# Optimization experiments

Hardware: AMD Instinct MI355X
Metric: run time of the kernel (lower is better)

Reference implementation:

```python
import jax, jax.numpy as jnp
from jax import lax

D_MODEL = 1024
BATCH = 8
SEQ = 4096
DEPTH = 4

GRID_W = 64
CTX_LEN = 256
N_MIXERS = 3
D_FF = 2816
EPS = 1e-6
Q_BLOCK = 128
ROPE_THETA = 10000.0
N_MOD = 9

A_HEADS = 8
A_NOPE = 128
A_ROPE = 64
A_V = 128
A_Q_RANK = 384
A_KV_RANK = 256

B_HEADS = 8
B_KV_HEADS = 2
B_HEAD_DIM = 128
B_GROUP = B_HEADS // B_KV_HEADS

C_HEADS = 16
C_HEAD_DIM = 64
C_WIN_ROWS = 8
C_WIN_COLS = 16

N_A_LAYERS = (DEPTH + 2) // 3
N_B_LAYERS = (DEPTH + 1) // 3
N_C_LAYERS = DEPTH // 3


def rmsnorm(x, g):
    xf = x.astype(jnp.float32)
    y = xf * lax.rsqrt(jnp.mean(xf * xf, axis=-1, keepdims=True) + EPS)
    return (y * g.astype(jnp.float32)).astype(x.dtype)


def axial_rope(rows, rot_dim):
    n = rot_dim // 4
    inv_freq = ROPE_THETA ** (-jnp.arange(n, dtype=jnp.float32) / n)
    t = jnp.arange(rows * GRID_W, dtype=jnp.int32)
    r = (t // GRID_W).astype(jnp.float32)
    col = (t % GRID_W).astype(jnp.float32)
    ang = jnp.concatenate([r[:, None] * inv_freq[None, :], col[:, None] * inv_freq[None, :]], axis=-1)
    return jnp.cos(ang), jnp.sin(ang)


def apply_rope(x, cos, sin):
    half = x.shape[-1] // 2
    xf = x.astype(jnp.float32)
    x1, x2 = xf[..., :half], xf[..., half:]
    cs, sn = cos[None, :, None, :], sin[None, :, None, :]
    return jnp.concatenate([x1 * cs - x2 * sn, x2 * cs + x1 * sn], axis=-1).astype(x.dtype)


def blocked_attention(q, k, v, scale):
    b, t, hk, g, dk = q.shape
    nb = t // Q_BLOCK
    qb = jnp.moveaxis(q.reshape(b, nb, Q_BLOCK, hk, g, dk), 1, 0)

    def one_block(qi):
        s = jnp.einsum('bqhgd,bshd->bhgqs', qi, k, preferred_element_type=jnp.float32) * scale
        p = jax.nn.softmax(s, axis=-1).astype(v.dtype)
        return jnp.einsum('bhgqs,bshd->bqhgd', p, v)

    o = lax.map(one_block, qb)
    return jnp.moveaxis(o, 0, 1).reshape(b, t, hk * g * v.shape[-1])


def half_ffn(x, g, shift, scale, gate, w13, w2):
    h = rmsnorm(x, g) * (1 + scale) + shift
    hg, hu = jnp.split(h @ w13, 2, axis=-1)
    return x + 0.5 * gate * ((jax.nn.silu(hg) * hu) @ w2)


def mla_qkv(h, w_in, q_norm_g, kv_norm_g, w_uq, w_ukv, rope, with_q):
    b, t, _ = h.shape
    if with_q:
        proj = h @ w_in
        c_q, rest = proj[..., :A_Q_RANK], proj[..., A_Q_RANK:]
    else:
        rest = h @ w_in[:, A_Q_RANK:]
    c_kv, k_r = rest[..., :A_KV_RANK], rest[..., A_KV_RANK:]
    kv = (rmsnorm(c_kv, kv_norm_g) @ w_ukv).reshape(b, t, A_HEADS, A_NOPE + A_V)
    k_nope, v = kv[..., :A_NOPE], kv[..., A_NOPE:]
    k_r = k_r[:, :, None, :]
    if rope is not None:
        k_r = apply_rope(k_r, *rope)
    k = jnp.concatenate([k_nope, jnp.broadcast_to(k_r, (b, t, A_HEADS, A_ROPE))], axis=-1)
    q = None
    if with_q:
        q = (rmsnorm(c_q, q_norm_g) @ w_uq).reshape(b, t, A_HEADS, A_NOPE + A_ROPE)
        if rope is not None:
            q = jnp.concatenate([q[..., :A_NOPE], apply_rope(q[..., A_NOPE:], *rope)], axis=-1)
    return q, k, v


def mixer_mla(h, hc, w_in, q_norm_g, kv_norm_g, w_uq, w_ukv, w_o, rope, ctx_out):
    scale = (A_NOPE + A_ROPE) ** -0.5
    q, k, v = mla_qkv(h, w_in, q_norm_g, kv_norm_g, w_uq, w_ukv, rope, True)
    qc, kc, vc = mla_qkv(hc, w_in, q_norm_g, kv_norm_g, w_uq, w_ukv, None, ctx_out)
    o_lat = blocked_attention(q[:, :, :, None], jnp.concatenate([kc, k], axis=1),
                              jnp.concatenate([vc, v], axis=1), scale) @ w_o
    o_ctx = None
    if ctx_out:
        o_ctx = blocked_attention(qc[:, :, :, None], kc, vc, scale) @ w_o
    return o_lat, o_ctx


def gqa_qkv(h, w_qkv, q_norm_g, k_norm_g, rope, with_q):
    b, t, _ = h.shape
    qw = B_HEADS * B_HEAD_DIM
    kw = B_KV_HEADS * B_HEAD_DIM
    if with_q:
        proj = h @ w_qkv
        q, rest = proj[..., :qw], proj[..., qw:]
    else:
        rest = h @ w_qkv[:, qw:]
    k = rmsnorm(rest[..., :kw].reshape(b, t, B_KV_HEADS, B_HEAD_DIM), k_norm_g)
    v = rest[..., kw:].reshape(b, t, B_KV_HEADS, B_HEAD_DIM)
    if rope is not None:
        k = apply_rope(k, *rope)
    if with_q:
        q = rmsnorm(q.reshape(b, t, B_HEADS, B_HEAD_DIM), q_norm_g)
        if rope is not None:
            q = apply_rope(q, *rope)
        q = q.reshape(b, t, B_KV_HEADS, B_GROUP, B_HEAD_DIM)
    else:
        q = None
    return q, k, v


def mixer_gqa(h, hc, w_qkv, q_norm_g, k_norm_g, w_o, rope, ctx_out):
    scale = B_HEAD_DIM ** -0.5
    q, k, v = gqa_qkv(h, w_qkv, q_norm_g, k_norm_g, rope, True)
    qc, kc, vc = gqa_qkv(hc, w_qkv, q_norm_g, k_norm_g, None, ctx_out)
    o_lat = blocked_attention(q, jnp.concatenate([kc, k], axis=1),
                              jnp.concatenate([vc, v], axis=1), scale) @ w_o
    o_ctx = None
    if ctx_out:
        o_ctx = blocked_attention(qc, kc, vc, scale) @ w_o
    return o_lat, o_ctx


def mixer_neighbourhood(h, hc, w_qkv, rpb, w_o, ctx_out):
    b, t, _ = h.shape
    rows = t // GRID_W
    kr = min(C_WIN_ROWS, rows)
    hd = C_HEADS * C_HEAD_DIM
    scale = C_HEAD_DIM ** -0.5
    proj = h @ w_qkv
    qg = proj[..., :hd].reshape(b, rows, GRID_W, C_HEADS, C_HEAD_DIM)
    kg = proj[..., hd:2 * hd].reshape(b, rows, GRID_W, C_HEADS, C_HEAD_DIM)
    vg = proj[..., 2 * hd:].reshape(b, rows, GRID_W, C_HEADS, C_HEAD_DIM)
    tc = hc.shape[1]
    if ctx_out:
        pc = hc @ w_qkv
        qc = pc[..., :hd].reshape(b, tc, C_HEADS, C_HEAD_DIM)
        pc = pc[..., hd:]
    else:
        pc = hc @ w_qkv[:, hd:]
    kc = pc[..., :hd].reshape(b, tc, C_HEADS, C_HEAD_DIM)
    vc = pc[..., hd:].reshape(b, tc, C_HEADS, C_HEAD_DIM)

    cols = jnp.arange(GRID_W, dtype=jnp.int32)
    col_start = jnp.clip(cols - C_WIN_COLS // 2, 0, GRID_W - C_WIN_COLS)
    col_idx = col_start[:, None] + jnp.arange(C_WIN_COLS, dtype=jnp.int32)[None, :]
    col_off = col_idx - cols[:, None] + (C_WIN_COLS - 1)

    def one_row(r):
        r0 = jnp.clip(r - kr // 2, 0, rows - kr)
        k_rows = lax.dynamic_slice_in_dim(kg, r0, kr, axis=1)
        v_rows = lax.dynamic_slice_in_dim(vg, r0, kr, axis=1)
        k_win = k_rows[:, :, col_idx]
        v_win = v_rows[:, :, col_idx]
        q_r = lax.dynamic_index_in_dim(qg, r, axis=1, keepdims=False)
        s_loc = jnp.einsum('bqhd,bkqwhd->bhqkw', q_r, k_win, preferred_element_type=jnp.float32) * scale
        row_off = r0 + jnp.arange(kr, dtype=jnp.int32) - r + (C_WIN_ROWS - 1)
        bias = rpb[:, row_off[:, None, None], col_off[None, :, :]]
        s_loc = s_loc + jnp.transpose(bias, (0, 2, 1, 3)).astype(jnp.float32)[None]
        s_ctx = jnp.einsum('bqhd,bchd->bhqc', q_r, kc, preferred_element_type=jnp.float32) * scale
        s = jnp.concatenate([s_ctx, s_loc.reshape(b, C_HEADS, GRID_W, kr * C_WIN_COLS)], axis=-1)
        p = jax.nn.softmax(s, axis=-1).astype(vg.dtype)
        p_ctx = p[..., :tc]
        p_loc = p[..., tc:].reshape(b, C_HEADS, GRID_W, kr, C_WIN_COLS)
        return (jnp.einsum('bhqc,bchd->bqhd', p_ctx, vc)
                + jnp.einsum('bhqkw,bkqwhd->bqhd', p_loc, v_win))

    o = lax.map(one_row, jnp.arange(rows, dtype=jnp.int32))
    o_lat = jnp.moveaxis(o, 0, 1).reshape(b, t, hd) @ w_o
    o_ctx = None
    if ctx_out:
        o_ctx = blocked_attention(qc[:, :, :, None], kc, vc, scale) @ w_o
    return o_lat, o_ctx


def _dense(k, shape, fan_in, gain=1.0):
    return jax.random.normal(k, shape, jnp.float32) * (gain * fan_in ** -0.5)


def _gain(k, shape):
    return 1.0 + 0.02 * jax.random.normal(k, shape, jnp.float32)


def setup_inputs(seed: int = 0) -> dict:
    key = jax.random.key(seed)
    ks = jax.random.split(key, 32)
    D = D_MODEL
    return {
        'x': jax.random.normal(ks[0], (BATCH, SEQ, D), jnp.float32),
        'c': jax.random.normal(ks[1], (BATCH, D), jnp.float32),
        'ctx': jax.random.normal(ks[2], (BATCH, CTX_LEN, D), jnp.float32),
        'c_ctx': jax.random.normal(ks[3], (D,), jnp.float32),
        'norm_g': _gain(ks[4], (DEPTH, 3, D)),
        'w_mod': _dense(ks[5], (DEPTH, D, N_MOD * D), D, 0.5),
        'b_mod': 0.02 * jax.random.normal(ks[6], (DEPTH, N_MOD * D), jnp.float32),
        'ffn1_w13': _dense(ks[7], (DEPTH, D, 2 * D_FF), D),
        'ffn1_w2': _dense(ks[8], (DEPTH, D_FF, D), D_FF),
        'ffn2_w13': _dense(ks[9], (DEPTH, D, 2 * D_FF), D),
        'ffn2_w2': _dense(ks[10], (DEPTH, D_FF, D), D_FF),
        'a_w_in': _dense(ks[11], (N_A_LAYERS, D, A_Q_RANK + A_KV_RANK + A_ROPE), D),
        'a_q_norm': _gain(ks[12], (N_A_LAYERS, A_Q_RANK)),
        'a_kv_norm': _gain(ks[13], (N_A_LAYERS, A_KV_RANK)),
        'a_w_uq': _dense(ks[14], (N_A_LAYERS, A_Q_RANK, A_HEADS * (A_NOPE + A_ROPE)), A_Q_RANK),
        'a_w_ukv': _dense(ks[15], (N_A_LAYERS, A_KV_RANK, A_HEADS * (A_NOPE + A_V)), A_KV_RANK),
        'a_w_o': _dense(ks[16], (N_A_LAYERS, A_HEADS * A_V, D), A_HEADS * A_V),
        'b_w_qkv': _dense(ks[17], (N_B_LAYERS, D, (B_HEADS + 2 * B_KV_HEADS) * B_HEAD_DIM), D),
        'b_q_norm': _gain(ks[18], (N_B_LAYERS, B_HEAD_DIM)),
        'b_k_norm': _gain(ks[19], (N_B_LAYERS, B_HEAD_DIM)),
        'b_w_o': _dense(ks[20], (N_B_LAYERS, B_HEADS * B_HEAD_DIM, D), B_HEADS * B_HEAD_DIM),
        'c_w_qkv': _dense(ks[21], (N_C_LAYERS, D, 3 * C_HEADS * C_HEAD_DIM), D),
        'c_rpb': 0.1 * jax.random.normal(ks[22], (N_C_LAYERS, C_HEADS, 2 * C_WIN_ROWS - 1, 2 * C_WIN_COLS - 1), jnp.float32),
        'c_w_o': _dense(ks[23], (N_C_LAYERS, C_HEADS * C_HEAD_DIM, D), C_HEADS * C_HEAD_DIM),
        'final_norm_g': _gain(ks[24], (D,)),
    }


def reference(x, c, ctx, c_ctx, norm_g, w_mod, b_mod, ffn1_w13, ffn1_w2, ffn2_w13, ffn2_w2,
              a_w_in, a_q_norm, a_kv_norm, a_w_uq, a_w_ukv, a_w_o,
              b_w_qkv, b_q_norm, b_k_norm, b_w_o,
              c_w_qkv, c_rpb, c_w_o, final_norm_g):
    rows = x.shape[1] // GRID_W
    rope_a = axial_rope(rows, A_ROPE)
    rope_b = axial_rope(rows, B_HEAD_DIM)
    xc = ctx
    sc = jax.nn.silu(c)[:, None, :]
    scc = jax.nn.silu(c_ctx)
    for i in range(DEPTH):
        ctx_out = i < DEPTH - 1
        m = jnp.split(sc @ w_mod[i] + b_mod[i], N_MOD, axis=-1)
        mc = jnp.split(scc @ w_mod[i] + b_mod[i], N_MOD, axis=-1)
        x = half_ffn(x, norm_g[i, 0], m[0], m[1], m[2], ffn1_w13[i], ffn1_w2[i])
        xc = half_ffn(xc, norm_g[i, 0], mc[0], mc[1], mc[2], ffn1_w13[i], ffn1_w2[i])
        h = rmsnorm(x, norm_g[i, 1]) * (1 + m[4]) + m[3]
        hc = rmsnorm(xc, norm_g[i, 1]) * (1 + mc[4]) + mc[3]
# ... rest of the reference not shown
```

## Files before the change

kernel.hip:

```cpp
#include <hip/hip_runtime.h>
#include <hip/hip_bf16.h>
#include <hip/hip_cooperative_groups.h>
#include <cstdio>
#include <cstdint>
namespace cg = cooperative_groups;
typedef unsigned short bf16_t;
constexpr int DM = 1024, NB = 8, SEQ = 4096, ML = NB * SEQ, CTXL = 256, MC = NB * CTXL, MT = ML + MC, DFF = 2816, DEPTH = 4;
constexpr float EPS = 1e-6f;
constexpr float LOG2_THETA = 13.287712379549449f;
constexpr size_t MiB = 1u << 20;
constexpr size_t WS_MOD = 1 * MiB, WS_SS = 3 * MiB, WS_GM = 5 * MiB, WS_SWUP = 6 * MiB, WS_SWPR = 8 * MiB, WS_XC = 9 * MiB, WS_W = 17 * MiB, WS_XN = 174 * MiB, WS_TMP = 242 * MiB, WS_END = 532 * MiB;
constexpr size_t T_XG2 = 188 * MiB;
constexpr size_t W_LAYER = 17301504, W_13A = 0, W_2A = 5767168, W_13B = 8650752, W_2B = 14417920;
constexpr size_t W_MX = 69206016, W_ASZ = 2949120, W_A_IN = 0, W_A_UQ = 786432, W_A_UKV = 1376256, W_A_O = 1900544;
constexpr size_t W_MXB = W_MX + 2 * W_ASZ, W_B_QKV = 0, W_B_O = 1572864;
constexpr size_t W_MXC = W_MXB + 2621440, W_C_QKV = 0, W_C_O = 3145728;
static_assert(W_MXC + 4194304 == 81920000 && WS_W + 81920000ull * 2 <= WS_XN, "weight map");
constexpr size_t T_ACT = 0;
constexpr size_t T_AQ = 0, T_ACQN = 102 * MiB, T_ACKVN = 128 * MiB, T_AKR = 146 * MiB, T_AKV = 152 * MiB, T_APROJ = 152 * MiB;
constexpr size_t T_PROJ = 0;
static_assert(WS_TMP + T_AKV + (size_t)MT * 2048 * 2 <= WS_END && WS_TMP + (size_t)MT * 3072 * 2 <= WS_END, "tmp map");
constexpr int LDS_BYTES = 147456;

struct KP { const float* in[25]; float* out; unsigned char* ws; };
// ... 421 lines not shown
#define TILEP(bc, bl, ld, j) ((const char*)((j) < u.nctx ? (bc) + (long)(j) * 64 * (ld) : (bl) + (long)((j) - u.nctx) * 64 * (ld)))
#define LDB(base, off) (*reinterpret_cast<const bf16x8*>((base) + (off)))
#define SLOAD(i, j) do { const char* kp_ = TILEP(u.k1c, u.k1l, LDK1, j); const char* vp_ = TILEP(u.vc, u.vl, LDV, j); \
    if constexpr (DK >= 128) { st[i].k0 = LDB(kp_, kof); st[i].k1 = LDB(kp_ + 32 * LDK1 * 2, kof); } \
    if constexpr (DK == 192) { const char* k2_ = TILEP(u.k2c, u.k2l, LDK2, j); st[i].k2 = LDB(k2_, k2of); } \
    if constexpr (DK == 64) { st[i].k0 = LDB(kp_, kof); } \
    if constexpr (DV == 128) { st[i].v0 = LDB(vp_, vof); st[i].v1 = LDB(vp_ + 32 * LDV * 2, vof); } \
    else { st[i].v0 = LDB(vp_, vof); } } while (0)
#define SWRITE(b, i) do { \
    if constexpr (DV == 128) { *(bf16x8*)(V_lds + (b) * VBYT + v_st<DV>(sr, sc)) = st[i].v0; *(bf16x8*)(V_lds + (b) * VBYT + v_st<DV>(32 + sr, sc)) = st[i].v1; } \
    else { *(bf16x8*)(V_lds + (b) * VBYT + v_st<DV>(sr6, sc6)) = st[i].v0; } \
    if constexpr (DK >= 128) { *(bf16x8*)(K_lds + (b) * KBYT + kswz<DK>(sr, sc * 2)) = st[i].k0; *(bf16x8*)(K_lds + (b) * KBYT + kswz<DK>(32 + sr, sc * 2)) = st[i].k1; } \
    if constexpr (DK == 192) { *(bf16x8*)(K_lds + (b) * KBYT + kswz<DK>(sr6, 256 + sc6 * 2)) = st[i].k2; } \
    if constexpr (DK == 64) { *(bf16x8*)(K_lds + (b) * KBYT + kswz<DK>(sr6, sc6 * 2)) = st[i].k0; } } while (0)
#define SWAIT() do { if constexpr (SD == 2 && NLD == 4) asm volatile("s_waitcnt vmcnt(4)" ::: "memory"); else if constexpr (SD == 2 && NLD == 2) asm volatile("s_waitcnt vmcnt(2)" ::: "memory"); \
    else asm volatile("s_waitcnt vmcnt(0)" ::: "memory"); } while (0)
#define RESC(a) do { if (__any((a) < 1.f)) { if (hi == 0) al_l[r32] = (a); asm volatile("s_waitcnt lgkmcnt(0)" ::: "memory"); \
    _Pragma("unroll") for (int d = 0; d < NO; ++d) _Pragma("unroll") for (int r = 0; r < 16; ++r) o[d][r] *= al_l[crow(r, hi)]; } } while (0)
#define MASK(P0, P1, j) do { if constexpr (MODE == 1) { if ((j) >= u.nctx) { const int krow_ = u.klo + (j) - u.nctx; const bool rowok_ = krow_ >= r0w && krow_ < r0w + 8; \
    int dr_ = krow_ - qrow + 7; dr_ = dr_ < 0 ? 0 : (dr_ > 14 ? 14 : dr_); nb_mask(P0, P1, rowok_, dr_ * 128 + 64 - qcol, cs, hi, T); } } } while (0)
  f32x16 pA0, pA1, pB0, pB1; float mnA, mnB, alA, alB; bf16x8 pa0, pa1, pa2, pa3; const int NT = u.nt;
  constexpr int SE = 0, SO = SD - 1;
  SLOAD(SE, 0); asm volatile("s_waitcnt vmcnt(0)" ::: "memory"); SWRITE(0, SE); __syncthreads();
  qkt<DK>(pA0, pA1, K_lds, qr, qlds, r32, hi); MASK(pA0, pA1, 0); partialSM(pA0, pA1, m_reg, mnA, alA, C, thr);
  SLOAD(SO, 1); if constexpr (SD == 2) { if (2 < NT) SLOAD(SE, 2); }
  SWAIT(); SWRITE(1, SO); __syncthreads();
  for (int j = 1; j + 1 < NT; j += 2) {
    SBAR(); qkt<DK>(pB0, pB1, K_lds + KBYT, qr, qlds, r32, hi); MASK(pB0, pB1, j);
    finishSM(pA0, pA1, alA, l_reg, pa0, pa1, pa2, pa3); SBAR();
    SLOAD(SO, j + SD); SBAR();
    pv_all<DV>(o, vb0, pa0, pa1, pa2, pa3); partialSM(pB0, pB1, m_reg, mnB, alB, C, thr);
    __syncthreads(); SWAIT(); SWRITE(0, SE);
    RESC(alB); __syncthreads();
    SBAR(); qkt<DK>(pA0, pA1, K_lds, qr, qlds, r32, hi); MASK(pA0, pA1, j + 1);
    finishSM(pB0, pB1, alB, l_reg, pa0, pa1, pa2, pa3); SBAR();
    if (SD == 1 || j + 3 < NT) SLOAD(SE, j + 1 + SD); SBAR();
    pv_all<DV>(o, vb0 + VBYT, pa0, pa1, pa2, pa3); partialSM(pA0, pA1, m_reg, mnA, alA, C, thr);
    __syncthreads(); SWAIT(); SWRITE(1, SO);
    RESC(alA); __syncthreads();
  }
  SBAR(); qkt<DK>(pB0, pB1, K_lds + KBYT, qr, qlds, r32, hi); MASK(pB0, pB1, NT - 1);
  finishSM(pA0, pA1, alA, l_reg, pa0, pa1, pa2, pa3); SBAR();
  pv_all<DV>(o, vb0, pa0, pa1, pa2, pa3); partialSM(pB0, pB1, m_reg, mnB, alB, C, thr);
  __syncthreads(); RESC(alB);
  finishSM(pB0, pB1, alB, l_reg, pa0, pa1, pa2, pa3); SBAR();
  pv_all<DV>(o, vb0 + VBYT, pa0, pa1, pa2, pa3);
  if (hi == 0) li_l[r32] = l_reg; asm volatile("s_waitcnt lgkmcnt(0)" ::: "memory");
  float rli[16];
#pragma unroll
  for (int r = 0; r < 16; ++r) rli[r] = __builtin_amdgcn_rcpf(li_l[crow(r, hi)]);
  bf16_t* Ow = u.o + (long)(wid * 32) * LDO;
#pragma unroll
  for (int r = 0; r < 16; ++r) { const int orow = crow(r, hi);
#pragma unroll
    for (int d0 = 0; d0 < NO; ++d0) Ow[orow * LDO + d0 * 32 + r32] = f2bf1(o[d0][r] * rli[r]); }
#undef TILEP
#undef LDB
#undef SLOAD
#undef SWRITE
#undef SWAIT
#undef RESC
#undef MASK
}
#undef SBAR
}
#ifndef EN
#define EN 127
#endif
#ifndef AEN
#define AEN 7
#endif
#ifndef REP_ATTN
#define REP_ATTN 1
#endif
#ifndef REP_UP
#define REP_UP 1
#endif
#ifndef REP_NORM
#define REP_NORM 1
#endif
#ifndef REP_PLAIN
#define REP_PLAIN 1
#endif

#define LAS __attribute__((address_space(3)))
typedef float f32x4 __attribute__((ext_vector_type(4)));
typedef unsigned u32x4v __attribute__((ext_vector_type(4)));
typedef unsigned u32x2v __attribute__((ext_vector_type(2)));

__device__ __forceinline__ unsigned f2bf(float f) { unsigned u = __builtin_bit_cast(unsigned, f); return (u + 0x7fffu + ((u >> 16) & 1u)) >> 16; }
__device__ __forceinline__ unsigned pk2(float lo, float hi) { return f2bf(lo) | (f2bf(hi) << 16); }
__device__ __forceinline__ float bf2f(unsigned short b) { return __builtin_bit_cast(float, (unsigned)b << 16); }
__device__ __forceinline__ float bflo(unsigned w) { return __builtin_bit_cast(float, w << 16); }
__device__ __forceinline__ float bfhi(unsigned w) { return __builtin_bit_cast(float, w & 0xffff0000u); }
__device__ __forceinline__ float wave_sum(float v) {
#pragma unroll
    for (int o = 1; o < 64; o <<= 1) v += __shfl_xor(v, o);
    return v;
}
#define LDS_WAIT() asm volatile("s_waitcnt lgkmcnt(0)" ::: "memory")

__device__ __forceinline__ void transpose_item(const float* W, int K, int N, bf16_t* WT, int mode, LAS float* scr, int item, int lane) {
    const int nblk = N / 32, kb = item / nblk, nb = item % nblk, k0 = 64 * kb, n0 = 32 * nb;
    int drow0 = n0;
    if (mode == 1) drow0 = n0 < DFF ? ((n0 >> 7) * 256 + (n0 & 127)) : (((n0 - DFF) >> 7) * 256 + 128 + ((n0 - DFF) & 127));
#pragma unroll 8
    for (int i = 0; i < 32; ++i) { const int kk = 2 * i + (lane >> 5); scr[kk * 33 + (lane & 31)] = W[(size_t)(k0 + kk) * N + n0 + (lane & 31)]; }
    LDS_WAIT(); asm volatile("" ::: "memory");
    const int c = lane & 7;
#pragma unroll
    for (int j = 0; j < 4; ++j) { const int n = (lane >> 3) + 8 * j; const LAS float* s = scr + (8 * c) * 33 + n;
        u32x4v o; o.x = pk2(s[0 * 33], s[1 * 33]); o.y = pk2(s[2 * 33], s[3 * 33]); o.z = pk2(s[4 * 33], s[5 * 33]); o.w = pk2(s[6 * 33], s[7 * 33]);
        *(u32x4v*)(WT + (size_t)(drow0 + n) * K + k0 + 8 * c) = o; }
    LDS_WAIT(); asm volatile("" ::: "memory");
}
__device__ __forceinline__ void cvt_job(const KP& p, bf16_t* Wb, int job, const float*& src, int& K, int& N, bf16_t*& dst, int& mode) {
    mode = 0;
    if (job < 16) { const int l = job >> 2, t = job & 3; bf16_t* lb = Wb + (size_t)l * W_LAYER;
        if (t == 0)      { src = p.in[7]  + (size_t)l * 1024 * 5632; K = 1024; N = 5632; dst = lb + W_13A; mode = 1; }
        else if (t == 1) { src = p.in[8]  + (size_t)l * 2816 * 1024; K = 2816; N = 1024; dst = lb + W_2A; }
        else if (t == 2) { src = p.in[9]  + (size_t)l * 1024 * 5632; K = 1024; N = 5632; dst = lb + W_13B; mode = 1; }
        else             { src = p.in[10] + (size_t)l * 2816 * 1024; K = 2816; N = 1024; dst = lb + W_2B; }
    } else if (job < 24) { const int a = job - 16, j = a >> 2, t = a & 3; bf16_t* mb = Wb + W_MX + (size_t)j * W_ASZ;
        if (t == 0)      { src = p.in[11] + (size_t)j * 1024 * 704;  K = 1024; N = 704;  dst = mb + W_A_IN; }
        else if (t == 1) { src = p.in[14] + (size_t)j * 384 * 1536;  K = 384;  N = 1536; dst = mb + W_A_UQ; }
        else if (t == 2) { src = p.in[15] + (size_t)j * 256 * 2048;  K = 256;  N = 2048; dst = mb + W_A_UKV; }
        else             { src = p.in[16] + (size_t)j * 1024 * 1024; K = 1024; N = 1024; dst = mb + W_A_O; }
    } else if (job == 24) { src = p.in[17]; K = 1024; N = 1536; dst = Wb + W_MXB + W_B_QKV; }
    else if (job == 25)   { src = p.in[20]; K = 1024; N = 1024; dst = Wb + W_MXB + W_B_O; }
    else if (job == 26)   { src = p.in[21]; K = 1024; N = 3072; dst = Wb + W_MXC + W_C_QKV; }
    else                  { src = p.in[23]; K = 1024; N = 1024; dst = Wb + W_MXC + W_C_O; }
}
__device__ __forceinline__ void gemv9_item(LAS float* sv, LAS float* red, const float* W, int ldw, int N, int n0, const float* bias, float* out, int ldo, int tid) {
    const int cg4 = tid & 31, ks = tid >> 5;
    const bool cv = n0 + cg4 * 4 < N;
    const float* wp = W + (size_t)(ks * 64) * ldw + n0 + cg4 * 4;
    f32x4 acc[9];
#pragma unroll
    for (int j = 0; j < 9; ++j) acc[j] = (f32x4){0.f, 0.f, 0.f, 0.f};
    if (cv) {
#pragma unroll 4
        for (int k = 0; k < 64; ++k) { const f32x4 w = *(const f32x4*)(wp + (size_t)k * ldw);
#pragma unroll
            for (int j = 0; j < 9; ++j) acc[j] += w * sv[j * 1024 + ks * 64 + k]; }
    }
#pragma unroll
    for (int j = 0; j < 9; ++j) *(LAS f32x4*)(red + (ks * 9 + j) * 128 + cg4 * 4) = acc[j];
    __syncthreads();
    for (int e = tid; e < 9 * 128; e += 512) { const int j = e >> 7, cidx = e & 127;
        if (n0 + cidx < N) { float s = bias ? bias[n0 + cidx] : 0.f;
#pragma unroll
            for (int q = 0; q < 16; ++q) s += red[(q * 9 + j) * 128 + cidx];
            out[(size_t)j * ldo + n0 + cidx] = s; } }
    __syncthreads();
}
__device__ __forceinline__ void prologue_phase(const KP& p, LAS unsigned char* lds, int tid, int lane, int wave, int G) {
    bf16_t* Wb = (bf16_t*)(p.ws + WS_W);
    {
        LAS float* sv = (LAS float*)lds;
        LAS float* red = (LAS float*)(lds + 40960);
        const float* c = p.in[1]; const float* cc = p.in[3];
        for (int e = tid; e < 9 * 1024; e += 512) { const float x = e < 8192 ? c[e] : cc[e - 8192]; sv[e] = x / (1.0f + __expf(-x)); }
        __syncthreads();
        float* MOD = (float*)(p.ws + WS_MOD);
        for (int item = blockIdx.x; item < 288; item += G) {
            const int colg = item * 128, l = colg / 9216, n0 = colg % 9216;
// ... 141 lines not shown
        bf16_t* pr = PROJ + (size_t)row * 1536;
        const bool lat = row < ML; const int t = row & 4095; const float pos = (float)(lane < 32 ? (t >> 6) : (t & 63));
        const float ang = pos * invf; const float cs = lat ? __cosf(ang) : 1.0f, sn = lat ? __sinf(ang) : 0.0f;
#pragma unroll 2
        for (int hh = 0; hh < 10; ++hh) {
            bf16_t* hp = pr + hh * 128; const float* g = hh < 8 ? gq : gk;
            const float x1 = bf2f(hp[lane]), x2 = bf2f(hp[64 + lane]);
            const float rstd = __builtin_amdgcn_rsqf(wave_sum(x1 * x1 + x2 * x2) * (1.0f / 128.0f) + EPS);
            const float y1 = x1 * rstd * g[lane], y2 = x2 * rstd * g[64 + lane];
            hp[lane] = (bf16_t)f2bf(y1 * cs - y2 * sn); hp[64 + lane] = (bf16_t)f2bf(y2 * cs + y1 * sn);
        }
    }
}

__device__ __forceinline__ void attn_phase(int kind, const KP& p, int jm, char* lds, int G) {
    unsigned char* ws = p.ws; bf16_t* XN = (bf16_t*)(ws + WS_XN);
    const int bid = blockIdx.x;
#if AEN & 1
    if (kind == 0) {
        const bf16_t* Q = (const bf16_t*)(ws + WS_TMP + T_AQ); const bf16_t* KV = (const bf16_t*)(ws + WS_TMP + T_AKV); const bf16_t* KR = (const bf16_t*)(ws + WS_TMP + T_AKR);
        const int nlat = 1024, ntot = nlat + 64;
        for (int uidx = bid; uidx < ntot; uidx += G) {
            att::AUnit u; int b, h; size_t qrow;
            if (uidx < nlat) { const int rnd = uidx / G, xcd = bid & 7, slot = bid >> 3; const int pair = rnd * 16 + xcd * 2 + (slot >> 4); b = pair >> 3; h = pair & 7; qrow = (size_t)b * SEQ + (size_t)(slot & 15) * 256; u.nt = 68; }
            else { const int c = uidx - nlat; b = c >> 3; h = c & 7; qrow = (size_t)ML + (size_t)b * CTXL; u.nt = 4; }
            const size_t crow0 = (size_t)ML + (size_t)b * CTXL, lrow0 = (size_t)b * SEQ;
            u.q = Q + qrow * 1536 + h * 192;
            u.k1c = KV + crow0 * 2048 + h * 256; u.k1l = KV + lrow0 * 2048 + h * 256;
            u.k2c = KR + crow0 * 64; u.k2l = KR + lrow0 * 64;
            u.vc = u.k1c + 128; u.vl = u.k1l + 128;
            u.o = XN + qrow * 1024 + h * 128; u.nctx = 4; u.C = 0.07216878364870322f * 1.4426950408889634f;
            u.R0 = 0; u.klo = 0; u.rpb = nullptr;
            att::attn_unit<192, 128, 0, 1, 1536, 2048, 64, 2048, 1024>(u, lds);
        }
    }
#endif
#if AEN & 2
    if (kind == 1) {
        const bf16_t* PR = (const bf16_t*)(ws + WS_TMP + T_PROJ);
        const int nlat = 1024, ntot = nlat + 64;
        for (int uidx = bid; uidx < ntot; uidx += G) {
            att::AUnit u; int b, h; size_t qrow;
            if (uidx < nlat) { const int rnd = uidx / G, xcd = bid & 7, slot = bid >> 3; const int pair = rnd * 16 + xcd * 2 + (slot >> 4); b = pair >> 3; h = pair & 7; qrow = (size_t)b * SEQ + (size_t)(slot & 15) * 256; u.nt = 68; }
            else { const int c = uidx - nlat; b = c >> 3; h = c & 7; qrow = (size_t)ML + (size_t)b * CTXL; u.nt = 4; }
            const int kvh = h >> 2;
            const size_t crow0 = (size_t)ML + (size_t)b * CTXL, lrow0 = (size_t)b * SEQ;
            u.q = PR + qrow * 1536 + h * 128;
            u.k1c = PR + crow0 * 1536 + 1024 + kvh * 128; u.k1l = PR + lrow0 * 1536 + 1024 + kvh * 128;
            u.k2c = nullptr; u.k2l = nullptr;
            u.vc = u.k1c + 256; u.vl = u.k1l + 256;
            u.o = XN + qrow * 1024 + h * 128; u.nctx = 4; u.C = 0.08838834764831845f * 1.4426950408889634f;
            u.R0 = 0; u.klo = 0; u.rpb = nullptr;
            att::attn_unit<128, 128, 0, 2, 1536, 1536, 64, 1536, 1024>(u, lds);
        }
    }
#endif
#if AEN & 4
    if (kind == 2) {
        const bf16_t* PR = (const bf16_t*)(ws + WS_TMP + T_PROJ);
        const float* rpb = p.in[22] + (size_t)jm * 16 * 15 * 31;
        const int nlat = 2048, ntot = nlat + 128;
        for (int uidx = bid; uidx < ntot; uidx += G) {
            att::AUnit u; int b, h; size_t qrow; u.R0 = 0; u.klo = 0;
            if (uidx < nlat) { const int rnd = uidx / G, xcd = bid & 7, slot = bid >> 3; const int pair = rnd * 16 + xcd * 2 + (slot >> 4); b = pair >> 4; h = pair & 15;
                const int R0 = (slot & 15) * 4; qrow = (size_t)b * SEQ + (size_t)R0 * 64;
                int klo = R0 - 4; klo = klo < 0 ? 0 : (klo > 56 ? 56 : klo);
                int khi = R0 - 1; khi = khi < 0 ? 0 : (khi > 56 ? 56 : khi); khi += 7;
                if (((khi - klo + 1) & 1) != 0) { if (khi < 63) ++khi; else --klo; }
                u.R0 = R0; u.klo = klo; u.nt = 4 + (khi - klo + 1); }
            else { const int c = uidx - nlat; b = c >> 4; h = c & 15; qrow = (size_t)ML + (size_t)b * CTXL; u.nt = 4; }
            const size_t crow0 = (size_t)ML + (size_t)b * CTXL, lrow0 = (size_t)b * SEQ + (size_t)u.klo * 64;
            u.q = PR + qrow * 3072 + h * 64;
            u.k1c = PR + crow0 * 3072 + 1024 + h * 64; u.k1l = PR + lrow0 * 3072 + 1024 + h * 64;
            u.k2c = nullptr; u.k2l = nullptr;
            u.vc = u.k1c + 1024; u.vl = u.k1l + 1024;
            u.o = XN + qrow * 1024 + h * 64; u.nctx = 4; u.C = 0.125f * 1.4426950408889634f;
            u.rpb = rpb + (size_t)h * 15 * 31;
            att::attn_unit<64, 64, 1, 2, 3072, 3072, 64, 3072, 1024>(u, lds);
        }
    }
#endif
}

enum { T_SKIP = 0, T_NORM, T_UP, T_RES, T_PLAIN, T_ELT_A1, T_ELT_A2, T_ELT_B, T_ATTN };

__global__ void __launch_bounds__(512, 2) fwd_mega(KP p, int ph_lo, int ph_hi) {
    extern __shared__ __attribute__((aligned(16))) unsigned char lds_raw[];
    cg::grid_group grid = cg::this_grid();
    LAS unsigned char* lds = (LAS unsigned char*)lds_raw;
    const int G = gridDim.x, NGW = G * 8;
    unsigned char* ws = p.ws;
    bf16_t* Wb = (bf16_t*)(ws + WS_W); bf16_t* XN = (bf16_t*)(ws + WS_XN); float* XC = (float*)(ws + WS_XC); float* MOD = (float*)(ws + WS_MOD);
    unsigned char* tmp = ws + WS_TMP;
    int phase = 0, repc = 0;
#define SEAM() do { ++phase; if (phase > ph_lo && phase < ph_hi) grid.sync(); } while (0)
#define ACTIVE() (phase >= ph_lo && phase < ph_hi)
#if EN & 64
    if (ACTIVE()) { int tl_ = threadIdx.x; asm volatile("" : "+v"(tl_)); prologue_phase(p, lds, tl_, tl_ & 63, __builtin_amdgcn_readfirstlane(tl_ >> 6), G); }
#endif
    SEAM();
    if (ACTIVE()) { int tl_ = threadIdx.x; asm volatile("" : "+v"(tl_)); pre_phase(p, lds, tl_, tl_ & 63, __builtin_amdgcn_readfirstlane(tl_ >> 6), G); }
    SEAM();
    for (int l = 0; l < DEPTH; ++l) {
        const int kind = l % 3, jm = l / 3;
        const float* modl = MOD + (size_t)l * 9 * 9216;
        bf16_t* WL = Wb + (size_t)l * W_LAYER;
        for (int s = 0; s < 13; ++s) {
            int type;
            switch (s) {
            case 1: case 11: type = T_UP; break;
            case 2: case 9: case 12: type = T_RES; break;
            case 4: type = T_PLAIN; break;
            case 5: type = kind == 0 ? T_ELT_A1 : (kind == 1 ? T_ELT_B : T_SKIP); break;
            case 6: type = kind == 0 ? T_PLAIN : T_SKIP; break;
            case 7: type = kind == 0 ? T_ELT_A2 : T_SKIP; break;
            case 8: type = T_ATTN; break;
            default: type = T_SKIP; break;
            }
            if (type == T_SKIP) continue;
            if (ACTIVE()) {
                int tl_ = threadIdx.x; asm volatile("" : "+v"(tl_)); const int lane = tl_ & 63; const int gw = blockIdx.x * 8 + __builtin_amdgcn_readfirstlane(tl_ >> 6);
                switch (type) {
#if EN & 2
                case T_UP: { const int half = s == 1 ? 0 : 1;
                    pg8::Gemm g{half ? (const bf16_t*)(tmp + T_XG2) : XN, WL + (half ? W_13B : W_13A), MT, 2 * DFF, DM}; pg8::StaticOrder S; S.init(MT, 2 * DFF, G, (int)blockIdx.x, DM, 0);
                    pg8::EpiSwiglu E{l, half};
                    pg8::gemm_phase<pg8::EpiSwiglu, pg8::StaticOrder, true, true>(lds, g, S, E); } break;
#endif
#if EN & 4
                case T_RES: { const bf16_t* gA; const bf16_t* gB; int gK;
                    if (s == 9) { gA = XN; gK = 1024; gB = kind == 0 ? Wb + W_MX + (size_t)jm * W_ASZ + W_A_O : (kind == 1 ? Wb + W_MXB + W_B_O : Wb + W_MXC + W_C_O); }
                    else { gA = (const bf16_t*)(tmp + T_ACT); gK = DFF; gB = WL + (s == 2 ? W_2A : W_2B); }
                    pg8::Gemm g{gA, gB, MT, DM, gK}; pg8::StaticOrder S; S.init(MT, DM, G, (int)blockIdx.x, gK, 0);
                    pg8::EpiRes E{l, s};
                    pg8::gemm_phase<pg8::EpiRes, pg8::StaticOrder, true, true>(lds, g, S, E); } break;
#endif
#if EN & 8
                case T_PLAIN: {
                    const int ngem = s == 6 ? 2 : 1;
                    for (int gi = 0; gi < ngem; ++gi) {
                        const bf16_t* gA; const bf16_t* gB; int gN, gK; bf16_t* gO; int ssidx = -1;
                        if (s == 4) { gA = XN; gK = 1024; ssidx = l * 3 + 1;
                            if (kind == 0)      { gB = Wb + W_MX + (size_t)jm * W_ASZ + W_A_IN; gN = 768; gO = (bf16_t*)(tmp + T_APROJ); }
                            else if (kind == 1) { gB = Wb + W_MXB + W_B_QKV; gN = 1536; gO = (bf16_t*)(tmp + T_PROJ); }
                            else                { gB = Wb + W_MXC + W_C_QKV; gN = 3072; gO = (bf16_t*)(tmp + T_PROJ); } }
                        else if (gi == 0) { gA = (const bf16_t*)(tmp + T_ACQN); gB = Wb + W_MX + (size_t)jm * W_ASZ + W_A_UQ; gN = 1536; gK = 384; gO = (bf16_t*)(tmp + T_AQ); }
                        else { gA = (const bf16_t*)(tmp + T_ACKVN); gB = Wb + W_MX + (size_t)jm * W_ASZ + W_A_UKV; gN = 2048; gK = 256; gO = (bf16_t*)(tmp + T_AKV); }
                        pg8::Gemm g{gA, gB, MT, gN, gK}; pg8::StaticOrder S; S.init(MT, gN, G, (int)blockIdx.x, gK, 0);
                        pg8::EpiBf16N E{gO, gN, ssidx, l};
                        pg8::gemm_phase<pg8::EpiBf16N, pg8::StaticOrder, true, true>(lds, g, S, E);
                        __syncthreads();
                    } } break;
#endif
#if EN & 16
                case T_ELT_A1: mla_norm_phase((const bf16_t*)(tmp + T_APROJ), p.in[12] + (size_t)jm * 384, p.in[13] + (size_t)jm * 256,
                                              (bf16_t*)(tmp + T_ACQN), (bf16_t*)(tmp + T_ACKVN), (bf16_t*)(tmp + T_AKR), gw, NGW, lane); break;
                case T_ELT_A2: mla_qrope_phase((bf16_t*)(tmp + T_AQ), gw, NGW, lane); break;
                case T_ELT_B: gqa_normrope_phase((bf16_t*)(tmp + T_PROJ), p.in[18] + (size_t)jm * 128, p.in[19] + (size_t)jm * 128, gw, NGW, lane); break;
#endif
#if EN & 32
                case T_ATTN: attn_phase(kind, p, jm, (char*)lds_raw, G); break;
#endif
                default: break;
                }
            }
            SEAM();
            { const int nrep_ = (type == T_ATTN) ? REP_ATTN : (type == T_UP) ? REP_UP : (type == T_PLAIN) ? REP_PLAIN : 1;
              if (repc + 1 < nrep_) { ++repc; --s; } else repc = 0; }
        }
    }
    if (ACTIVE()) { int tl_ = threadIdx.x; asm volatile("" : "+v"(tl_)); final_norm_phase(p.out, p.in[24], blockIdx.x * 8 + __builtin_amdgcn_readfirstlane(tl_ >> 6), NGW, tl_ & 63); }
#undef SEAM
#undef ACTIVE
}

extern "C" void kernel_launch(void* const* d_in, const int* in_sizes, int n_in, void* d_out, int out_size, void* d_ws, size_t ws_size, hipStream_t stream) {
    static int grid = 0;
    if (grid == 0) {
        if (n_in != 25 || out_size != ML * DM || ws_size < WS_END) { fprintf(stderr, "kernel_launch: unexpected shapes: n_in %d out %d ws %zu (need %zu)\n", n_in, out_size, ws_size, (size_t)WS_END); grid = -1; return; }
        int dev = 0, cus = 0, per_cu = 0;
        hipGetDevice(&dev); hipDeviceGetAttribute(&cus, hipDeviceAttributeMultiprocessorCount, dev);
        if (hipFuncSetAttribute((const void*)fwd_mega, hipFuncAttributeMaxDynamicSharedMemorySize, LDS_BYTES) != hipSuccess) { fprintf(stderr, "kernel_launch: hipFuncSetAttribute failed\n"); grid = -1; return; }
        if (hipOccupancyMaxActiveBlocksPerMultiprocessor(&per_cu, (const void*)fwd_mega, 512, LDS_BYTES) != hipSuccess || per_cu < 1) { fprintf(stderr, "kernel_launch: occupancy query says %d\n", per_cu); per_cu = 1; }
        (void)hipGetLastError();
        grid = cus;
        fprintf(stderr, "kernel_launch: grid %d (cus %d, per_cu %d)\n", grid, cus, per_cu);
    }
    if (grid < 0) return;
    KP p{};
    for (int i = 0; i < 25; ++i) p.in[i] = (const float*)d_in[i];
    p.out = (float*)d_out; p.ws = (unsigned char*)d_ws;
#ifndef N_LAUNCH_SPLIT
    int lo = 0, hi = 1 << 30;
    void* args[] = {&p, &lo, &hi};
    hipError_t e = hipLaunchCooperativeKernel((const void*)fwd_mega, dim3(grid), dim3(512), args, LDS_BYTES, stream);
    if (e != hipSuccess) fprintf(stderr, "cooperative launch failed: %s (grid %d)\n", hipGetErrorString(e), grid);
#else
    const int nph = 2 + DEPTH * 13;
    for (int ph = 0; ph < nph; ++ph) { int lo = ph, hi = ph + 1; void* args[] = {&p, &lo, &hi};
        hipError_t e = hipLaunchCooperativeKernel((const void*)fwd_mega, dim3(grid), dim3(512), args, LDS_BYTES, stream);
        if (e != hipSuccess) { fprintf(stderr, "launch %d failed: %s\n", ph, hipGetErrorString(e)); break; } }
#endif
}
```

Before: 10.39 ms.

## Replace cooperative grid.sync with hierarchical per-XCD atomic barrier

```diff
diff --git a/kernel.hip b/kernel.hip
--- a/kernel.hip
+++ b/kernel.hip
@@ -527,6 +527,18 @@
 #ifndef REP_PLAIN
 #define REP_PLAIN 1
 #endif
+#ifndef EXTRA_SYNCS
+#define EXTRA_SYNCS 0
+#endif
+#ifndef REP_PRO
+#define REP_PRO 1
+#endif
+#ifndef REP_PRE
+#define REP_PRE 1
+#endif
+#ifndef REP_A1
+#define REP_A1 1
+#endif
 
 #define LAS __attribute__((address_space(3)))
 typedef float f32x4 __attribute__((ext_vector_type(4)));
@@ -834,6 +846,74 @@
 #endif
 }
 
+#define XB_TMO      128
+#define XB_XCNT(j)  (256  + 64 * (j))
+#define XB_XSUB(j)  (1280 + 64 * (j))
+#define XB_XGEN(j)  (2304 + 64 * (j))
+#define XB_TOP      3328
+#define XB_TOPGEN   3392
+#define XCD_BAR_WORDS 3456
+#define XB_SPIN_CAP (1u << 18)
+
+__device__ __forceinline__ unsigned xb_ld(unsigned* p)              { return __hip_atomic_load(p, __ATOMIC_RELAXED, __HIP_MEMORY_SCOPE_AGENT); }
+__device__ __forceinline__ unsigned xb_add(unsigned* p, unsigned v) { return __hip_atomic_fetch_add(p, v, __ATOMIC_RELAXED, __HIP_MEMORY_SCOPE_AGENT); }
+__device__ __forceinline__ unsigned xb_xcc_id() { return (unsigned)__builtin_amdgcn_s_getreg((3 << 11) | 20) & 0xFu; }
+#define XB_SPIN(cond, bar) do { unsigned _sp = 0; while (cond) { __builtin_amdgcn_s_sleep(1); \
+    if ((++_sp & 255u) == 0u) { if (xb_ld(&(bar)[XB_TMO])) break; if (_sp > XB_SPIN_CAP) { atomicAdd(&(bar)[XB_TMO], 1u); break; } } } } while (0)
+
+struct XcdBarrier {
+    unsigned* bar; unsigned x;
+    volatile LAS unsigned* st;
+};
+
+__device__ __forceinline__ XcdBarrier xcd_barrier_post(unsigned* bar, volatile LAS unsigned* st) {
+    XcdBarrier b; b.bar = bar; b.x = xb_xcc_id(); b.st = st;
+    if (threadIdx.x == 0) (void)xb_add(&bar[XB_XCNT(b.x)], 1u);
+    return b;
+}
+__device__ __forceinline__ void xcd_barrier_complete(unsigned* bar, unsigned x, unsigned& nloc, unsigned& nx) {
+    const unsigned G = gridDim.x * gridDim.y * gridDim.z;
+    unsigned sum, cnt, mine, sp = 0u;
+    for (;;) {
+        sum = 0u; cnt = 0u; mine = 0u;
+#pragma unroll
+        for (unsigned j = 0; j < 16; ++j) { const unsigned c = xb_ld(&bar[XB_XCNT(j)]); sum += c; cnt += (c > 0u) ? 1u : 0u; mine = (j == x) ? c : mine; }
+        if (sum == G) break;
+        __builtin_amdgcn_s_sleep(1);
+        if ((++sp & 255u) == 0u) { if (xb_ld(&bar[XB_TMO])) break; if (sp > XB_SPIN_CAP) { atomicAdd(&bar[XB_TMO], 1u); break; } }
+    }
+    nloc = mine > 0u ? mine : 1u; nx = cnt > 0u ? cnt : 1u;
+}
+
+__device__ __forceinline__ void xcd_barrier(const XcdBarrier& b) {
+    asm volatile("s_waitcnt vmcnt(0)" ::: "memory");
+    __syncthreads();
+    if (threadIdx.x == 0) {
+        unsigned* bar = b.bar;
+        __builtin_amdgcn_s_waitcnt(0);
+        unsigned nloc = b.st[0], nx = b.st[1];
+        if (nloc == 0u) { xcd_barrier_complete(bar, b.x, nloc, nx); b.st[0] = nloc; b.st[1] = nx; }
+        const unsigned old = xb_add(&bar[XB_XSUB(b.x)], 1u);
+        const unsigned gen = old / nloc;
+        if (old + 1u == (gen + 1u) * nloc) {
+            __builtin_amdgcn_fence(__ATOMIC_RELEASE, "agent");
+            asm volatile("s_waitcnt vmcnt(0)" ::: "memory");
+            const unsigned og = xb_add(&bar[XB_TOP], 1u);
+            const unsigned tg = og / nx;
+            if (og + 1u == (tg + 1u) * nx) xb_add(&bar[XB_TOPGEN], 1u);
+            else XB_SPIN(xb_ld(&bar[XB_TOPGEN]) == tg, bar);
+            __builtin_amdgcn_fence(__ATOMIC_ACQUIRE, "agent");
+            xb_add(&bar[XB_XGEN(b.x)], 1u);
+            asm volatile("s_waitcnt vmcnt(0)" ::: "memory");
+        } else {
+            XB_SPIN(xb_ld(&bar[XB_XGEN(b.x)]) == gen, bar);
+            __builtin_amdgcn_fence(__ATOMIC_ACQUIRE, "agent");
+            asm volatile("s_waitcnt vmcnt(0)" ::: "memory");
+        }
+    }
+    __syncthreads();
+}
+
 enum { T_SKIP = 0, T_NORM, T_UP, T_RES, T_PLAIN, T_ELT_A1, T_ELT_A2, T_ELT_B, T_ATTN };
 
 __global__ void __launch_bounds__(512, 2) fwd_mega(KP p, int ph_lo, int ph_hi) {
@@ -845,14 +925,21 @@
     bf16_t* Wb = (bf16_t*)(ws + WS_W); bf16_t* XN = (bf16_t*)(ws + WS_XN); float* XC = (float*)(ws + WS_XC); float* MOD = (float*)(ws + WS_MOD);
     unsigned char* tmp = ws + WS_TMP;
     int phase = 0, repc = 0;
-#define SEAM() do { ++phase; if (phase > ph_lo && phase < ph_hi) grid.sync(); } while (0)
+    for (int u_ = threadIdx.x; u_ < (LDS_BYTES - 131072) / 4; u_ += 512) ((LAS unsigned*)(lds + 131072))[u_] = 0u;
+    __syncthreads();
+    (void)xcd_barrier_post((unsigned*)ws + 4096, (volatile LAS unsigned*)(lds + 131072 + 320) + 8);
+#define SEAM() do { ++phase; if (phase > ph_lo && phase < ph_hi) { if (phase == 1) grid.sync(); else { XcdBarrier bar_; bar_.bar = (unsigned*)KARGS()->ws + 4096; bar_.x = xb_xcc_id(); bar_.st = (volatile LAS unsigned*)(lds + 131072 + 320) + 8; xcd_barrier(bar_); } } } while (0)
 #define ACTIVE() (phase >= ph_lo && phase < ph_hi)
 #if EN & 64
+    for (int rep_ = 0; rep_ < REP_PRO; ++rep_) {
     if (ACTIVE()) { int tl_ = threadIdx.x; asm volatile("" : "+v"(tl_)); prologue_phase(p, lds, tl_, tl_ & 63, __builtin_amdgcn_readfirstlane(tl_ >> 6), G); }
-#endif
+    SEAM(); }
+#else
     SEAM();
+#endif
+    for (int rep_ = 0; rep_ < REP_PRE; ++rep_) {
     if (ACTIVE()) { int tl_ = threadIdx.x; asm volatile("" : "+v"(tl_)); pre_phase(p, lds, tl_, tl_ & 63, __builtin_amdgcn_readfirstlane(tl_ >> 6), G); }
-    SEAM();
+    SEAM(); }
     for (int l = 0; l < DEPTH; ++l) {
         const int kind = l % 3, jm = l / 3;
         const float* modl = MOD + (size_t)l * 9 * 9216;
@@ -917,10 +1004,11 @@
                 }
             }
             SEAM();
-            { const int nrep_ = (type == T_ATTN) ? REP_ATTN : (type == T_UP) ? REP_UP : (type == T_PLAIN) ? REP_PLAIN : 1;
+            { const int nrep_ = (type == T_ATTN) ? REP_ATTN : (type == T_UP) ? REP_UP : (type == T_PLAIN) ? REP_PLAIN : (type == T_ELT_A1) ? REP_A1 : 1;
               if (repc + 1 < nrep_) { ++repc; --s; } else repc = 0; }
         }
     }
+    for (int es_ = 0; es_ < EXTRA_SYNCS; ++es_) { XcdBarrier bar_; bar_.bar = (unsigned*)KARGS()->ws + 4096; bar_.x = xb_xcc_id(); bar_.st = (volatile LAS unsigned*)(lds + 131072 + 320) + 8; xcd_barrier(bar_); }
     if (ACTIVE()) { int tl_ = threadIdx.x; asm volatile("" : "+v"(tl_)); final_norm_phase(p.out, p.in[24], blockIdx.x * 8 + __builtin_amdgcn_readfirstlane(tl_ >> 6), NGW, tl_ & 63); }
 #undef SEAM
 #undef ACTIVE
@@ -942,15 +1030,9 @@
     KP p{};
     for (int i = 0; i < 25; ++i) p.in[i] = (const float*)d_in[i];
     p.out = (float*)d_out; p.ws = (unsigned char*)d_ws;
-#ifndef N_LAUNCH_SPLIT
+    if (hipMemsetAsync(d_ws, 0, 1u << 20, stream) != hipSuccess) { fprintf(stderr, "kernel_launch: hipMemsetAsync failed\n"); return; }
     int lo = 0, hi = 1 << 30;
     void* args[] = {&p, &lo, &hi};
     hipError_t e = hipLaunchCooperativeKernel((const void*)fwd_mega, dim3(grid), dim3(512), args, LDS_BYTES, stream);
     if (e != hipSuccess) fprintf(stderr, "cooperative launch failed: %s (grid %d)\n", hipGetErrorString(e), grid);
-#else
-    const int nph = 2 + DEPTH * 13;
-    for (int ph = 0; ph < nph; ++ph) { int lo = ph, hi = ph + 1; void* args[] = {&p, &lo, &hi};
-        hipError_t e = hipLaunchCooperativeKernel((const void*)fwd_mega, dim3(grid), dim3(512), args, LDS_BYTES, stream);
-        if (e != hipSuccess) { fprintf(stderr, "launch %d failed: %s\n", ph, hipGetErrorString(e)); break; } }
-#endif
-}
+}
```

After: 9.844 ms. 5.3% less time.
